# Performance work log

Measured on AMD Instinct MI355X. Metric: run time of the kernel, lower is better.

The kernel has to match this reference:

```python
"""One inference step of a 1-layer hybrid decoder (Hymba-style parallel head groups).

Each layer does the following.
- h = RMSNorm(x). One combined input projection h @ w_in of shape (D_MODEL, 4096) produces the
  HGRN2 group [q | f | i | g] (4 x 512) and the retention group [q | k | v | g] (4 x 512).
- HGRN2 group (4 heads, expand dim 128). f = lb + (1-lb)*sigmoid(W_f h) and k = 1 - f.
  The state update is S_t = diag(f_t) S_{t-1} + k_t i_t^T and the readout is o_t = S_t^T q_t.
  The readout then gets a per-head RMSNorm and a swish output gate.
- Retention group (4 heads, qk dim 128, v dim 128). Rotary positions are applied to q and k.
  Each head has a fixed decay gamma_h = 1 - 2^(-5-h), giving S_t = gamma S_{t-1} + k_t v_t^T
  and o_t = S_t^T q_t. The readout gets a per-head group norm and a swish gate.
- The two groups are concatenated (1024 wide) and passed through one output projection w_out;
  the result is added to the residual.
- h = RMSNorm(x), then up = h @ w_ffn_in of shape (2*D_FF). A causal depthwise conv of width 3
  over positions is applied to up, then u, g = split and the block output is
  (silu(g) * u) @ w_ffn_out, added to the residual.
- A final RMSNorm is applied after the last layer.
Both recurrences are computed chunkwise; within a chunk the decay is exact per token, so every
token reads exactly the state after itself (per-token causal).

Inputs:
  x_prompt (BATCH, SEQ, D_MODEL), positions 0..SEQ-1, starting from zero state.
  x_sample (DEC_BATCH, DEC_SEQ, D_MODEL), positions PAST_LEN..PAST_LEN+DEC_SEQ-1.
  state_hgrn (DEPTH, DEC_BATCH, H_A, DK_A, DV_A)
  state_ret  (DEPTH, DEC_BATCH, H_B, DK_B, DV_B)
  state_conv (DEPTH, DEC_BATCH, CONV_W-1, 2*D_FF): last 2 up-projected rows.
Returns (y_prompt, y_sample, new_hgrn_prompt, new_ret_prompt, new_conv_prompt,
         new_hgrn_sample, new_ret_sample, new_conv_sample):
  y_prompt (BATCH, SEQ, D_MODEL), y_sample (DEC_BATCH, DEC_SEQ, D_MODEL)
  new_hgrn_* (DEPTH, B, H_A, DK_A, DV_A), new_ret_* (DEPTH, B, H_B, DK_B, DV_B),
  new_conv_* (DEPTH, B, CONV_W-1, 2*D_FF), with B = BATCH or DEC_BATCH.
"""
import jax, jax.numpy as jnp
from jax import lax

D_MODEL = 1024
BATCH = 8
SEQ = 2048
DEPTH = 1
DEC_BATCH = 128
DEC_SEQ = 8
PAST_LEN = 16384

MIX_WIDTH = D_MODEL
A_WIDTH = MIX_WIDTH // 2
B_WIDTH = MIX_WIDTH - A_WIDTH
H_A = 4
DK_A = A_WIDTH // H_A
DV_A = A_WIDTH // H_A
H_B = 4
DK_B = B_WIDTH // H_B
DV_B = B_WIDTH // H_B
IN_WIDTH = 4 * A_WIDTH + 4 * B_WIDTH
D_FF = 2816
CONV_W = 3
CHUNK = 64
ROPE_BASE = 10000.0
EPS = 1e-6


F32 = jnp.float32


def _rmsnorm(x, w):
    xf = x.astype(F32)
    return xf * lax.rsqrt(jnp.mean(xf * xf, axis=-1, keepdims=True) + EPS) * w.astype(F32)


def _groupnorm(x, w):
    xf = x.astype(F32)
    mu = jnp.mean(xf, axis=-1, keepdims=True)
    xc = xf - mu
    return xc * lax.rsqrt(jnp.mean(xc * xc, axis=-1, keepdims=True) + EPS) * w.astype(F32)


def _heads(a, h):
    return a.reshape(a.shape[0], a.shape[1], h, -1)


def _rope(x, pos):
    half = x.shape[-1] // 2
    inv = 1.0 / (ROPE_BASE ** (jnp.arange(half, dtype=F32) / half))
    ang = pos.astype(F32)[:, None] * inv[None, :]
    cos = jnp.cos(ang)[None, :, None, :]
    sin = jnp.sin(ang)[None, :, None, :]
    x1, x2 = x[..., :half], x[..., half:]
    return jnp.concatenate([x1 * cos - x2 * sin, x1 * sin + x2 * cos], axis=-1)


def _chunk_len(t):
    return CHUNK if t % CHUNK == 0 else t


def _to_chunks(a, c):
    nb, nt, h, d = a.shape
    return a.reshape(nb, nt // c, c, h, d).transpose(1, 0, 3, 2, 4)


def _from_chunks(a):
    n, nb, h, c, d = a.shape
    return a.transpose(1, 0, 3, 2, 4).reshape(nb, n * c, h, d)


def _hgrn2_chunked(q, k, log_f, v, s0):
    """S_t = diag(f_t) S_{t-1} + k_t v_t^T, o_t = S_t^T q_t. q,k,log_f (B,T,H,DK); v (B,T,H,DV)."""
    c = _chunk_len(q.shape[1])
    mask = jnp.tril(jnp.ones((c, c), dtype=bool))[:, :, None]

    def step(S, inp):
        qq, kk, gg, vv = inp
        b = jnp.cumsum(gg, axis=2)
        rel = b[:, :, :, None, :] - b[:, :, None, :, :]
        dec = jnp.where(mask, jnp.exp(jnp.where(mask, rel, 0.0)), 0.0)
        scores = jnp.einsum('bhtd,bhsd,bhtsd->bhts', qq, kk, dec)
        o = (jnp.einsum('bhts,bhsv->bhtv', scores, vv)
             + jnp.einsum('bhtd,bhdv->bhtv', qq * jnp.exp(b), S))
        b_last = b[:, :, -1:, :]
        S_new = (jnp.exp(b_last[:, :, 0, :])[..., None] * S
                 + jnp.einsum('bhsd,bhsv->bhdv', kk * jnp.exp(b_last - b), vv))
        return S_new, o

    S, o = lax.scan(step, s0, (_to_chunks(q, c), _to_chunks(k, c), _to_chunks(log_f, c), _to_chunks(v, c)))
    return _from_chunks(o), S


def _retention_chunked(q, k, v, s0, log_gamma):
    """S_t = gamma S_{t-1} + k_t v_t^T, o_t = S_t^T q_t, per-head scalar gamma."""
    c = _chunk_len(q.shape[1])
    idx = jnp.arange(c, dtype=F32)
    rel = idx[:, None] - idx[None, :]
    causal = rel >= 0
    lg = log_gamma[:, None, None]
    dec = jnp.where(causal[None], jnp.exp(jnp.where(causal, rel, 0.0)[None] * lg), 0.0)
    inner = jnp.exp((idx + 1.0)[None, :] * log_gamma[:, None])[..., None]
    sdec = jnp.exp((c - 1.0 - idx)[None, :] * log_gamma[:, None])[..., None]
    cdec = jnp.exp(c * log_gamma)[:, None, None]

    def step(S, inp):
        qq, kk, vv = inp
        scores = jnp.einsum('bhtd,bhsd->bhts', qq, kk) * dec
        o = jnp.einsum('bhts,bhsv->bhtv', scores, vv) + jnp.einsum('bhtd,bhdv->bhtv', qq, S) * inner
        S_new = cdec * S + jnp.einsum('bhsd,bhsv->bhdv', kk * sdec, vv)
        return S_new, o

    S, o = lax.scan(step, s0, (_to_chunks(q, c), _to_chunks(k, c), _to_chunks(v, c)))
    return _from_chunks(o), S


def _token_mix(h, pos, s_a, s_b, w_in, lb, norm_a, norm_b, w_out):
    nb, nt, _ = h.shape
    proj = h @ w_in
    A, Bw = A_WIDTH, B_WIDTH
    qa, fa, ia, ga, qb, kb, vb, gb = jnp.split(
        proj, [A, 2 * A, 3 * A, 4 * A, 4 * A + Bw, 4 * A + 2 * Bw, 4 * A + 3 * Bw], axis=-1)
    lbh = lb.reshape(H_A, DK_A)
    f = lbh + (1.0 - lbh) * jax.nn.sigmoid(_heads(fa.astype(F32), H_A))
    oa, s_a_new = _hgrn2_chunked(_heads(qa.astype(F32), H_A), 1.0 - f, jnp.log(f),
                                 _heads(ia.astype(F32), H_A), s_a.astype(F32))
    oa = _rmsnorm(oa, norm_a) * jax.nn.silu(_heads(ga.astype(F32), H_A))
    log_gamma = jnp.log1p(-jnp.exp2(-5.0 - jnp.arange(H_B, dtype=F32)))
    qr = _rope(_heads(qb.astype(F32), H_B), pos)
    kr = _rope(_heads(kb.astype(F32), H_B), pos) * (DK_B ** -0.5)
    ob, s_b_new = _retention_chunked(qr, kr, _heads(vb.astype(F32), H_B), s_b.astype(F32), log_gamma)
    ob = _groupnorm(ob, norm_b) * jax.nn.silu(_heads(gb.astype(F32), H_B))
    o = jnp.concatenate([oa.reshape(nb, nt, A), ob.reshape(nb, nt, Bw)], axis=-1).astype(h.dtype)
    return o @ w_out, s_a_new, s_b_new


def _conv_ffn(h, buf, w_up, conv_w, conv_b, w_down):
    nt = h.shape[1]
    up = h @ w_up
    ext = jnp.concatenate([buf.astype(up.dtype), up], axis=1)
    c = conv_b + sum(ext[:, j:j + nt] * conv_w[j] for j in range(CONV_W))
    u, g = jnp.split(c, 2, axis=-1)
    return (jax.nn.silu(g) * u) @ w_down, ext[:, nt:]


def _trunk(x, pos, s_a, s_b, s_c, w_norm1, w_in, hgrn_lb, hgrn_norm_w, ret_norm_w, w_out,
           w_norm2, w_ffn_in, conv_w, conv_b, w_ffn_out, w_norm_f):
    lb_all = jnp.cumsum(jax.nn.softmax(hgrn_lb.astype(F32), axis=0), axis=0)
    na, nbs, nc = [], [], []
    for l in range(DEPTH):
        h = _rmsnorm(x, w_norm1[l]).astype(x.dtype)
        mix, sa, sb = _token_mix(h, pos, s_a[l], s_b[l], w_in[l], lb_all[l], hgrn_norm_w[l],
                                 ret_norm_w[l], w_out[l])
        x = x + mix
        h = _rmsnorm(x, w_norm2[l]).astype(x.dtype)
        ff, sc = _conv_ffn(h, s_c[l], w_ffn_in[l], conv_w[l], conv_b[l], w_ffn_out[l])
        x = x + ff
        na.append(sa); nbs.append(sb); nc.append(sc)
    y = _rmsnorm(x, w_norm_f).astype(x.dtype)
    return (y, jnp.stack(na).astype(x.dtype), jnp.stack(nbs).astype(x.dtype),
            jnp.stack(nc).astype(x.dtype))


def setup_inputs(seed: int = 0) -> dict:
    key = jax.random.key(seed)
    ks = jax.random.split(key, 20)
    nrm = jax.random.normal
    return {
        "x_prompt": nrm(ks[0], (BATCH, SEQ, D_MODEL), F32),
        "x_sample": nrm(ks[1], (DEC_BATCH, DEC_SEQ, D_MODEL), F32),
        "state_hgrn": 0.3 * nrm(ks[2], (DEPTH, DEC_BATCH, H_A, DK_A, DV_A), F32),
        "state_ret": 0.3 * nrm(ks[3], (DEPTH, DEC_BATCH, H_B, DK_B, DV_B), F32),
        "state_conv": nrm(ks[4], (DEPTH, DEC_BATCH, CONV_W - 1, 2 * D_FF), F32),
        "w_norm1": 1.0 + 0.02 * nrm(ks[5], (DEPTH, D_MODEL), F32),
        "w_in": nrm(ks[6], (DEPTH, D_MODEL, IN_WIDTH), F32) * D_MODEL ** -0.5,
        "hgrn_lb": 0.1 * nrm(ks[7], (DEPTH + 1, A_WIDTH), F32),
        "hgrn_norm_w": 1.0 + 0.02 * nrm(ks[8], (DEPTH, DV_A), F32),
        "ret_norm_w": 1.0 + 0.02 * nrm(ks[9], (DEPTH, DV_B), F32),
        "w_out": nrm(ks[10], (DEPTH, MIX_WIDTH, D_MODEL), F32) * MIX_WIDTH ** -0.5,
        "w_norm2": 1.0 + 0.02 * nrm(ks[11], (DEPTH, D_MODEL), F32),
        "w_ffn_in": nrm(ks[12], (DEPTH, D_MODEL, 2 * D_FF), F32) * D_MODEL ** -0.5,
        "conv_w": nrm(ks[13], (DEPTH, CONV_W, 2 * D_FF), F32) * CONV_W ** -0.5,
        "conv_b": 0.02 * nrm(ks[14], (DEPTH, 2 * D_FF), F32),
        "w_ffn_out": nrm(ks[15], (DEPTH, D_FF, D_MODEL), F32) * D_FF ** -0.5,
        "w_norm_f": 1.0 + 0.02 * nrm(ks[16], (D_MODEL,), F32),
    }


def reference(x_prompt, x_sample, state_hgrn, state_ret, state_conv, w_norm1, w_in, hgrn_lb,
              hgrn_norm_w, ret_norm_w, w_out, w_norm2, w_ffn_in, conv_w, conv_b, w_ffn_out,
              w_norm_f):
    nbp, ntp, _ = x_prompt.shape
    nts = x_sample.shape[1]
    pos_p = jnp.arange(ntp, dtype=jnp.int32)
    pos_s = PAST_LEN + jnp.arange(nts, dtype=jnp.int32)
    z_a = jnp.zeros((DEPTH, nbp, H_A, DK_A, DV_A), F32)
    z_b = jnp.zeros((DEPTH, nbp, H_B, DK_B, DV_B), F32)
    z_c = jnp.zeros((DEPTH, nbp, CONV_W - 1, 2 * D_FF), x_prompt.dtype)
    y_prompt, ha_p, rb_p, cv_p = _trunk(
        x_prompt, pos_p, z_a, z_b, z_c, w_norm1, w_in, hgrn_lb, hgrn_norm_w, ret_norm_w, w_out,
        w_norm2, w_ffn_in, conv_w, conv_b, w_ffn_out, w_norm_f)
    y_sample, ha_s, rb_s, cv_s = _trunk(
        x_sample, pos_s, state_hgrn, state_ret, state_conv, w_norm1, w_in, hgrn_lb, hgrn_norm_w,
        ret_norm_w, w_out, w_norm2, w_ffn_in, conv_w, conv_b, w_ffn_out, w_norm_f)
    return (y_prompt, y_sample, ha_p, rb_p, cv_p, ha_s, rb_s, cv_s)
```

## Files before the change

### kernel.hip

```cpp
#include <hip/hip_runtime.h>
#include <cstdio>
#include <cstdint>
namespace pg8 {
#define PG8_LAS __attribute__((address_space(3)))
typedef unsigned short bf16_t;
typedef short bf16x8 __attribute__((ext_vector_type(8)));
typedef float f32x4 __attribute__((ext_vector_type(4)));
typedef unsigned u32x4 __attribute__((ext_vector_type(4)));
typedef unsigned u32x2 __attribute__((ext_vector_type(2)));
constexpr int BM = 256, BK = 64, HALF = 128, HTB = HALF * BK * 2  , STAGE_BYTES = 8 * HTB, NXCD = 8, WGM = 8;

__host__ __device__ __forceinline__ int lds_byte(int r, int c) { const int st = (r >> 4) * 2 + (c >> 5), rr = r & 15, cc = c & 31, ob = rr * 64 + cc * 2; return st * 1024 + (ob ^ (((ob >> 9) & 1) << 5)); }
__host__ __device__ __forceinline__ void stage_rc(int b, int& R, int& C) { const int st = b / 1024, sb = b % 1024, swz = sb ^ (((sb >> 9) & 1) << 5); R = (st >> 1) * 16 + swz / 64; C = (st & 1) * 32 + (swz % 64) / 2; }
__host__ __device__ __forceinline__ int perm32(int rho) { const int n = rho >> 4, i = rho & 15; return 8 * (i >> 2) + 4 * n + (i & 3); }

struct Unit { int pm, pn; };
struct Gemm { const bf16_t* A; const bf16_t* Bt; int M, N, K; };

struct StaticOrder {
    int nM, nN, nwg, G, c;
    __host__ __device__ void init(int M, int N, int G_, int c_) { nM = M / BM; nN = N / BM; nwg = nM * nN; G = G_; c = c_; }
    __host__ __device__ bool next(int i, Unit& u) const {
        const long L = (long)i * G + c; if (L >= nwg) return false;
        int wgid = (int)L; { const int q = nwg / NXCD, r = nwg % NXCD, xcd = wgid % NXCD, off = wgid / NXCD; wgid = (xcd < r ? xcd * (q + 1) : r * (q + 1) + (xcd - r) * q) + off; }
// ... 82 lines not shown
                unsigned Qp[4][4], Kp[4][4];
#pragma unroll
                for (int cpair = 0; cpair < 4; ++cpair) {
                    float qo[2][4], ko[2][4];
#pragma unroll
                    for (int cc = 0; cc < 2; ++cc) { const int c = 2 * cpair + cc, n = c >> 2, e = c & 3;
                        float lf[4], kk[4];
#pragma unroll
                        for (int m = 0; m < 4; ++m) { const float fa = acc[ai][1][m][n][e] * r[ai][m]; const float f = lbv[c] + (1.0f - lbv[c]) * fsigmoid(fa); lf[m] = flog2(f); kk[m] = 1.0f - f; }
                        if (!smp) {
#pragma unroll
                            for (int m = 0; m < 4; ++m) {
#pragma unroll
                                for (int d = 1; d < 16; d <<= 1) { const float t = __shfl_up(lf[m], d, 16); if (fr >= d) lf[m] += t; } }
                            float carry = 0.f;
#pragma unroll
                            for (int m = 0; m < 4; ++m) { lf[m] += carry; carry = __shfl(lf[m], 15, 16); }
                            if (fr == 15) DVP[((size_t)((u.pm * 4 + ai * 2 + wr) * 4 + hp)) * 128 + cp + c] = fexp2(lf[3]);
                        } else {
#pragma unroll
                            for (int m = 0; m < 4; ++m) {
#pragma unroll
                                for (int d = 1; d < 8; d <<= 1) { const float t = __shfl_up(lf[m], d, 8); if ((fr & 7) >= d) lf[m] += t; }
                                if ((fr & 7) == 7) { const int seq = (u.pm - 64) * 32 + ai * 16 + wr * 8 + m * 2 + (fr >> 3); DVS[((size_t)(seq * 4 + hp)) * 128 + cp + c] = fexp2(lf[m]); } }
                        }
#pragma unroll
                        for (int m = 0; m < 4; ++m) { const float eb = fexp2(lf[m]); qo[cc][m] = acc[ai][0][m][n][e] * r[ai][m] * eb; ko[cc][m] = kk[m] * frcp(eb); }
                    }
#pragma unroll
                    for (int m = 0; m < 4; ++m) { Qp[m][cpair] = cvt_pk_bf16(qo[0][m], qo[1][m]); Kp[m][cpair] = cvt_pk_bf16(ko[0][m], ko[1][m]); }
                }
#pragma unroll
                for (int m = 0; m < 4; ++m) { bf16_t* rowp = base + (size_t)(ai * HALF + m * 16) * 4096;
                    u32x4 w; w.x = Qp[m][0]; w.y = Qp[m][1]; w.z = Qp[m][2]; w.w = Qp[m][3]; *(u32x4*)rowp = w;
                    u32x4 k; k.x = Kp[m][0]; k.y = Kp[m][1]; k.z = Kp[m][2]; k.w = Kp[m][3]; *(u32x4*)(rowp + HALF) = k; }
            }
        } else {
            const int h = hp - 4; const float lg = flog2(1.0f - fexp2(-5.0f - (float)h));
            const bool isk = wc >= 2; const int j0 = cp & 63;
            bf16_t* obase = RB + (size_t)row0 * 4096 + u.pn * BM + (isk ? 128 : 0) + j0;
#pragma unroll
            for (int ai = 0; ai < 2; ++ai)
#pragma unroll
                for (int m = 0; m < 4; ++m) { const int row = row0 + ai * HALF + m * 16; const int p = smp ? 2048 + (row & 7) : (row & 2047), tau = smp ? (row & 7) : (row & 63);
                    const float dec = fexp2((float)(tau + 1) * lg); const float sc = (isk ? 0.08838834764831845f * frcp(dec) : dec) * r[ai][m];
                    const f32x4* tp = (const f32x4*)(ROPE + ((size_t)p * 64 + j0) * 2); const f32x4 t0 = tp[0], t1 = tp[1], t2 = tp[2], t3 = tp[3];
                    const float cs[8] = {t0[0], t0[2], t1[0], t1[2], t2[0], t2[2], t3[0], t3[2]}, sn[8] = {t0[1], t0[3], t1[1], t1[3], t2[1], t2[3], t3[1], t3[3]};
                    float o1[8], o2[8];
#pragma unroll
                    for (int c = 0; c < 8; ++c) { const float x1 = acc[ai][0][m][c >> 2][c & 3] * sc, x2 = acc[ai][1][m][c >> 2][c & 3] * sc; o1[c] = x1 * cs[c] - x2 * sn[c]; o2[c] = x1 * sn[c] + x2 * cs[c]; }
                    bf16_t* rowp = obase + (size_t)(ai * HALF + m * 16) * 4096;
                    u32x4 w; w.x = cvt_pk_bf16(o1[0], o1[1]); w.y = cvt_pk_bf16(o1[2], o1[3]); w.z = cvt_pk_bf16(o1[4], o1[5]); w.w = cvt_pk_bf16(o1[6], o1[7]); *(u32x4*)rowp = w;
                    u32x4 k; k.x = cvt_pk_bf16(o2[0], o2[1]); k.y = cvt_pk_bf16(o2[2], o2[3]); k.z = cvt_pk_bf16(o2[4], o2[5]); k.w = cvt_pk_bf16(o2[6], o2[7]); *(u32x4*)(rowp + 64) = k; }
        }
    }
};
template <class Epi, class Sched, bool ALIGN_EPI = false, bool SP2 = false, bool ABLK = false>
__device__ __forceinline__ void gemm_phase(PG8_LAS unsigned char* lds, const Gemm g, const Sched& S, const Epi& E) {
    int tid = threadIdx.x; asm volatile("" : "+v"(tid));
    const int wid = __builtin_amdgcn_readfirstlane(tid >> 6), lane = tid & 63, wr = wid >> 2, wc = wid & 3, fr = lane & 15, fq = lane >> 4;
    const int K = g.K, nt = K / BK;
    unsigned voffA[2], voffB[2];
#pragma unroll
    for (int i = 0; i < 2; ++i) { int R, C; stage_rc(tid * 16 + i * 8192, R, C); const int Rb = Epi::PERM ? ((R & ~31) + perm32(R & 31)) : R;
        voffA[i] = ABLK ? (unsigned)(((R >> 4) * (K >> 3) + (C >> 3)) * 256 + (R & 15) * 16) : (unsigned)(R * K + C) * 2u; voffB[i] = (unsigned)(Rb * K + C) * 2u; }
    const size_t kstep = (size_t)(BK * 2), kstepA = ABLK ? (size_t)(BK / 8) * 256 : kstep;
    const size_t hstep = (size_t)HALF * K * 2;
    const size_t tstep = 2 * hstep;
    const unsigned ldsw = (unsigned)wid * 1024u;
    const int aoff = lds_byte(wr * 64 + fr, fq * 8), boff = lds_byte(wc * 32 + fr, fq * 8);
#define PG8_SA(b, h) (((b) * 2 + (h)) * HTB)
#define PG8_SB(b, h) ((4 + (b) * 2 + (h)) * HTB)
#define PG8_STAGE(bufoff, gbase, voff) do { _Pragma("unroll") for (int _i = 0; _i < 2; ++_i) \
        __builtin_amdgcn_global_load_lds((const unsigned*)((const char*)(gbase) + (voff)[_i]), (PG8_LAS unsigned*)(lds + (bufoff) + ldsw + _i * 8192), 16, 0, 0); } while (0)
#define PG8_LDA(dst, b, h) do { _Pragma("unroll") for (int m = 0; m < 4; ++m) _Pragma("unroll") for (int k = 0; k < 2; ++k) dst[m][k] = *(const PG8_LAS bf16x8*)(lds + PG8_SA(b, h) + aoff + m * 2048 + k * 1024); } while (0)
#define PG8_LDB(dst, b, h) do { _Pragma("unroll") for (int n = 0; n < 2; ++n) _Pragma("unroll") for (int k = 0; k < 2; ++k) dst[n][k] = *(const PG8_LAS bf16x8*)(lds + PG8_SB(b, h) + boff + n * 2048 + k * 1024); } while (0)
#define PG8_MMA(ai, bj, At, Bt) do { __builtin_amdgcn_s_setprio(1); _Pragma("unroll") for (int m = 0; m < 4; ++m) _Pragma("unroll") for (int n = 0; n < 2; ++n) _Pragma("unroll") for (int k = 0; k < 2; ++k) \
        acc[ai][bj][m][n] = __builtin_amdgcn_mfma_f32_16x16x32_bf16(Bt[n][k], At[m][k], acc[ai][bj][m][n], 0, 0, 0); __builtin_amdgcn_s_setprio(0); } while (0)
#define PG8_WAIT_V(n) asm volatile("s_waitcnt vmcnt(" #n ")" ::: "memory")
#define PG8_WAIT_L(n) asm volatile("s_waitcnt lgkmcnt(" #n ")" ::: "memory")
#define PG8_BAR __builtin_amdgcn_s_barrier()
#define PG8_SCHED __builtin_amdgcn_sched_barrier(0)
    Unit cur, nxt; int ui = 0;
    if (!S.next(0, cur)) return;
    f32x4 acc[2][2][4][2];
#pragma unroll
    for (int a = 0; a < 2; ++a)
#pragma unroll
        for (int b = 0; b < 2; ++b)
#pragma unroll
            for (int m = 0; m < 4; ++m)
#pragma unroll
                for (int n = 0; n < 2; ++n) acc[a][b][m][n] = (f32x4){0.f, 0.f, 0.f, 0.f};
    bf16x8 At[4][2], B0[2][2], B1[2][2];
    const char* cA = (const char*)g.A + (size_t)cur.pm * tstep; const char* cB = (const char*)g.Bt + (size_t)cur.pn * tstep;
    S.a_ready(cur);
    if constexpr (SP2) {
        PG8_STAGE(PG8_SB(0, 0), cB, voffB); PG8_STAGE(PG8_SB(0, 1), cB + hstep, voffB); PG8_STAGE(PG8_SA(0, 0), cA, voffA); PG8_STAGE(PG8_SA(0, 1), cA + hstep, voffA);
        if (wr == 1) PG8_BAR;
        PG8_WAIT_V(2); PG8_BAR;
        PG8_STAGE(PG8_SB(1, 0), cB + kstep, voffB); PG8_STAGE(PG8_SA(1, 0), cA + kstepA, voffA); PG8_STAGE(PG8_SB(1, 1), cB + hstep + kstep, voffB);
        PG8_WAIT_V(6); PG8_BAR;
    } else {
        PG8_STAGE(PG8_SB(0, 0), cB, voffB); PG8_STAGE(PG8_SA(0, 0), cA, voffA); PG8_STAGE(PG8_SB(0, 1), cB + hstep, voffB); PG8_STAGE(PG8_SA(0, 1), cA + hstep, voffA);
        if (wr == 1) PG8_BAR;
        PG8_WAIT_V(4); PG8_BAR;
// ... 21 lines not shown
            } else {
            PG8_LDB(B0, 0, 0); PG8_SCHED; PG8_LDA(At, 0, 0); PG8_STAGE(PG8_SA(1, 1), a1 + hstep, voffA);
            PG8_WAIT_L(8); PG8_BAR; PG8_WAIT_L(0); PG8_MMA(0, 0, At, B0); PG8_BAR; PG8_SCHED;
            PG8_LDB(B1, 0, 1); PG8_STAGE(PG8_SB(0, 0), b2, voffB);
            PG8_BAR; PG8_WAIT_L(0); PG8_MMA(0, 1, At, B1); PG8_BAR;
            PG8_LDA(At, 0, 1); PG8_STAGE(PG8_SA(0, 0), a2, voffA);
            PG8_BAR; PG8_WAIT_L(0); PG8_MMA(1, 0, At, B0); PG8_BAR; PG8_SCHED;
            PG8_STAGE(PG8_SB(0, 1), b2 + hstep, voffB);
            PG8_WAIT_V(6); PG8_BAR; PG8_MMA(1, 1, At, B1); PG8_BAR;
            PG8_LDB(B0, 1, 0); PG8_SCHED; PG8_LDA(At, 1, 0); PG8_STAGE(PG8_SA(0, 1), a2 + hstep, voffA);
            PG8_WAIT_L(8); PG8_BAR; PG8_WAIT_L(0); PG8_MMA(0, 0, At, B0); PG8_BAR; PG8_SCHED;
            PG8_LDB(B1, 1, 1); PG8_STAGE(PG8_SB(1, 0), b3, voffB);
            PG8_BAR; PG8_WAIT_L(0); PG8_MMA(0, 1, At, B1); PG8_BAR;
            PG8_LDA(At, 1, 1); PG8_STAGE(PG8_SA(1, 0), a3, voffA);
            PG8_BAR; PG8_WAIT_L(0); PG8_MMA(1, 0, At, B0); PG8_BAR; PG8_SCHED;
            PG8_STAGE(PG8_SB(1, 1), b3 + hstep, voffB);
            PG8_WAIT_V(6); PG8_BAR; PG8_MMA(1, 1, At, B1); PG8_BAR;
            }
        }
        if constexpr (ALIGN_EPI) { if (wr == 0) PG8_BAR; }
        if constexpr (!Epi::AFTER_DRAIN) { E(acc, cur, wr, wc, fr, fq); S.done(cur); }
        if (!has_next) break;
#pragma unroll
        for (int a = 0; a < 2; ++a)
#pragma unroll
            for (int b = 0; b < 2; ++b)
#pragma unroll
                for (int m = 0; m < 4; ++m)
#pragma unroll
                    for (int n = 0; n < 2; ++n) acc[a][b][m][n] = (f32x4){0.f, 0.f, 0.f, 0.f};
        cur = nxt; cA = nA; cB = nB; ++ui;
        if constexpr (ALIGN_EPI) { if (wr == 1) PG8_BAR; }
    }
    PG8_WAIT_V(0);
    if constexpr (!ALIGN_EPI) { if (wr == 0) PG8_BAR; }
    PG8_BAR;
    if constexpr (Epi::AFTER_DRAIN) { E.fused(acc, cur, wr, wc, fr, fq, lds, wid, lane); S.done(cur); }
#undef PG8_SA
#undef PG8_SB
#undef PG8_STAGE
#undef PG8_LDA
#undef PG8_LDB
#undef PG8_MMA
#undef PG8_WAIT_V
#undef PG8_WAIT_L
#undef PG8_BAR
#undef PG8_SCHED
}
}
constexpr int NWAVES = 8;
constexpr int D = 1024, MP = 16384, MS = 1024, M = MP + MS;
constexpr int TP = 2048, NBP = 8, TS = 8, NBS = 128, PAST = 16384;
constexpr int INW = 4096, DFF = 2816, UPW = 5632, HD = 128, NH = 4;
constexpr int NHALF = 2, UPH_W = UPW / NHALF;
constexpr size_t MiB = 1u << 20, KiB = 1024;
constexpr size_t WS_CTL = 0, CTL_ZERO_BYTES = 320 * KiB;
constexpr size_t WS_SS2 = 64 * KiB, WS_SS3 = 192 * KiB;
constexpr size_t WS_WIN = 1 * MiB, WS_WOUT = 9 * MiB, WS_WUP = 11 * MiB, WS_WDN = 22 * MiB;
constexpr size_t WS_ROPE = 28 * MiB;
constexpr size_t WS_SS1 = 30 * MiB;
constexpr size_t WS_LB = 30 * MiB + 96 * KiB;
constexpr size_t WS_DVP = 30 * MiB + 128 * KiB;
constexpr size_t WS_DVS = 30 * MiB + 640 * KiB;
constexpr size_t WS_XB = 32 * MiB;
constexpr size_t WS_PROJ = 66 * MiB;
constexpr size_t WS_OHAT = 202 * MiB;
constexpr size_t WS_UPH = 66 * MiB, WS_ACT = 160 * MiB;
constexpr size_t WS_END = 256 * MiB;
static_assert(WS_WDN + (size_t)D * DFF * 2 <= WS_ROPE && WS_ROPE + 2056 * 64 * 8 <= WS_SS1 && WS_SS1 + M * 4 <= WS_XB && WS_XB + (size_t)M * D * 2 <= WS_PROJ, "ws map 1");
static_assert(WS_PROJ + (size_t)M * INW * 2 <= WS_OHAT && WS_OHAT + (size_t)M * D * 2 <= WS_END && WS_UPH + (size_t)M * UPH_W * 2 <= WS_ACT && WS_ACT + (size_t)M * DFF * 2 <= WS_END, "ws map 2");
constexpr int CW_TMO = 0, CW_CODE = 1, CW_BAR = 4096;
constexpr int RING_OFF = 0, RING_BYTES = 131072;
constexpr int LDSCTL_OFF = RING_BYTES, MISC_OFF = LDSCTL_OFF + 320;
constexpr int LDS_BYTES = 163840;
constexpr int RQK_OFF = 0, RV_OFF = 98304, RP_OFF = MISC_OFF + 128, RP_STRIDE = 144, RP_BYTES = 64 * RP_STRIDE, RSTAT_OFF = RP_OFF + 2 * RP_BYTES, RSTAT_BYTES = 4096, RDVEC_OFF = RSTAT_OFF + 2 * RSTAT_BYTES, R_END = RDVEC_OFF + 1536;
static_assert(RP_OFF % 16 == 0 && R_END <= LDS_BYTES, "LDS map");
#define GAS __attribute__((address_space(1)))
#define LAS __attribute__((address_space(3)))
typedef unsigned short bf16;
typedef unsigned v4u __attribute__((ext_vector_type(4)));
typedef unsigned v2u __attribute__((ext_vector_type(2)));
typedef float f32x4 __attribute__((ext_vector_type(4)));
typedef GAS unsigned gu32;
#define RLX_AGENT __ATOMIC_RELAXED, __HIP_MEMORY_SCOPE_AGENT
#define LDS_WAIT() asm volatile("s_waitcnt lgkmcnt(0)" ::: "memory")
#define VM_WAIT() asm volatile("s_waitcnt vmcnt(0)" ::: "memory")
__device__ __forceinline__ unsigned f2bf(float f) { unsigned u = __builtin_bit_cast(unsigned, f); return (u + 0x7fffu + ((u >> 16) & 1u)) >> 16; }
__device__ __forceinline__ unsigned pk2(float lo, float hi) { return f2bf(lo) | (f2bf(hi) << 16); }
__device__ __forceinline__ float bf2f(unsigned short h) { return __builtin_bit_cast(float, (unsigned)h << 16); }
__device__ __forceinline__ float bflo(unsigned w) { return __builtin_bit_cast(float, w << 16); }
__device__ __forceinline__ float bfhi(unsigned w) { return __builtin_bit_cast(float, w & 0xffff0000u); }

#define XB_TMO      128
#define XB_XCNT(j)  (256  + 64 * (j))
#define XB_XSUB(j)  (1280 + 64 * (j))
#define XB_XGEN(j)  (2304 + 64 * (j))
#define XB_TOP      3328
#define XB_TOPGEN   3392
#define XCD_BAR_WORDS 3456
#define XB_SPIN_CAP (1u << 18)

__device__ __forceinline__ unsigned xb_ld(unsigned* p)              { return __hip_atomic_load(p, __ATOMIC_RELAXED, __HIP_MEMORY_SCOPE_AGENT); }
__device__ __forceinline__ unsigned xb_add(unsigned* p, unsigned v) { return __hip_atomic_fetch_add(p, v, __ATOMIC_RELAXED, __HIP_MEMORY_SCOPE_AGENT); }
__device__ __forceinline__ unsigned xb_xcc_id() { return (unsigned)__builtin_amdgcn_s_getreg((3 << 11) | 20) & 0xFu; }
#define XB_SPIN(cond, bar) do { unsigned _sp = 0; while (cond) { __builtin_amdgcn_s_sleep(1); \
    if ((++_sp & 255u) == 0u) { if (xb_ld(&(bar)[XB_TMO])) break; if (_sp > XB_SPIN_CAP) { atomicAdd(&(bar)[XB_TMO], 1u); break; } } } } while (0)

struct XcdBarrier {
    unsigned* bar; unsigned x;
    volatile LAS unsigned* st;
};

__device__ __forceinline__ XcdBarrier xcd_barrier_post(unsigned* bar, volatile LAS unsigned* st) {
    XcdBarrier b; b.bar = bar; b.x = xb_xcc_id(); b.st = st;
    if (threadIdx.x == 0) (void)xb_add(&bar[XB_XCNT(b.x)], 1u);
    return b;
}
__device__ __forceinline__ void xcd_barrier_complete(unsigned* bar, unsigned x, unsigned& nloc, unsigned& nx) {
    const unsigned G = gridDim.x * gridDim.y * gridDim.z;
    unsigned sum, cnt, mine, sp = 0u;
    for (;;) {
        sum = 0u; cnt = 0u; mine = 0u;
#pragma unroll
// ... 236 lines not shown
          const int row0_ = REC_ROW0(c);
          char* ob = (char*)OHAT + ((size_t)(row0_ >> 4) * 128 + (RET ? 64 : 0) + REC_HEAD(c) * 16) * 256 + (SMP ? (row0_ & 8) * 16 : 0);
          if (SMP && c16 >= 8) ob = (char*)dummy;
#pragma unroll
          for (int ti = 0; ti < NT; ++ti) {
              const f32x4 a2 = *(const LAS f32x4*)(st + 512 + (16 * ti + c16) * 8), b2 = *(const LAS f32x4*)(st + 512 + (16 * ti + c16) * 8 + 4);
              const float m2 = ((a2[0] + a2[1]) + (a2[2] + a2[3])) + ((b2[0] + b2[1]) + (b2[2] + b2[3])); float mu = 0.f, rs;
              if (RET) { const f32x4 a1 = *(const LAS f32x4*)(st + (16 * ti + c16) * 8), b1 = *(const LAS f32x4*)(st + (16 * ti + c16) * 8 + 4);
                  mu = (((a1[0] + a1[1]) + (a1[2] + a1[3])) + ((b1[0] + b1[1]) + (b1[2] + b1[3]))) * (1.0f / HD); rs = __builtin_amdgcn_rsqf(fmaxf(m2 * (1.0f / HD) - mu * mu, 0.f) + 1e-6f); }
              else rs = __builtin_amdgcn_rsqf(m2 * (1.0f / HD) + 1e-6f);
              const f32x4 o = (O[ti] - mu) * rs * nw;
              v2u ow; ow.x = pg8::cvt_pk_bf16(o[0] * bflo(pg[ti].x), o[1] * bfhi(pg[ti].x)); ow.y = pg8::cvt_pk_bf16(o[2] * bflo(pg[ti].y), o[3] * bfhi(pg[ti].y));
              if (ABL_ON(2)) *(v2u*)(ob + (size_t)ti * (128 * 256) + ooff) = ow; } }
    }
    if (!SMP) {
#pragma unroll
        for (int i = 0; i < 8; ++i)
#pragma unroll
            for (int r = 0; r < 4; ++r) s_out[(size_t)(16 * i + 4 * g + r) * HD + 16 * w + c16] = S[i][r];
    }
    RBAR();
#undef ABL_ON
#undef REC_ROW0
#undef REC_UB
#undef REC_HEAD
#undef REC_LOADQK
#undef REC_STOREQK
#undef REC_LOADV
#undef REC_STOREV
#undef REC_LOADG
#undef REC_LOADS
#undef REC_PTILE
#undef REC_PHASE1
}

struct Args { const float* in[17]; float* out; unsigned char* ws; };
__global__ void __launch_bounds__(NWAVES * 64, 2) hyb_fwd(Args args) {
    extern __shared__ __attribute__((aligned(16))) unsigned char lds_raw[];
    LAS unsigned char* lds = (LAS unsigned char*)lds_raw;
    volatile LAS unsigned* MISC = (volatile LAS unsigned*)(lds + MISC_OFF);
    const int tid = threadIdx.x, lane = tid & 63, wave = __builtin_amdgcn_readfirstlane(tid >> 6);
    const int G = gridDim.x; const int bx = blockIdx.x; const int vcu = (G % 8 == 0) ? (bx % 8) * (G / 8) + bx / 8 : bx;
    unsigned char* ws = args.ws;
    gu32* ctl = (gu32*)(ws + WS_CTL);
    const float* x_prompt = args.in[0]; const float* x_sample = args.in[1]; const float* state_hgrn = args.in[2]; const float* state_ret = args.in[3]; const float* state_conv = args.in[4];
    const float* w_norm1 = args.in[5]; const float* w_in = args.in[6]; const float* hgrn_lb = args.in[7]; const float* hgrn_norm_w = args.in[8]; const float* ret_norm_w = args.in[9];
    const float* w_out = args.in[10]; const float* w_norm2 = args.in[11]; const float* w_ffn_in = args.in[12]; const float* conv_w = args.in[13]; const float* conv_b = args.in[14];
    const float* w_ffn_out = args.in[15]; const float* w_norm_f = args.in[16];
    float* out_y = args.out;
    float* out_hgp = out_y + (size_t)M * D; float* out_rtp = out_hgp + (size_t)NBP * NH * HD * HD; float* out_cvp = out_rtp + (size_t)NBP * NH * HD * HD;
    float* out_hgs = out_cvp + (size_t)NBP * 2 * UPW; float* out_rts = out_hgs + (size_t)NBS * NH * HD * HD; float* out_cvs = out_rts + (size_t)NBS * NH * HD * HD;
    bf16* WIN = (bf16*)(ws + WS_WIN); bf16* WOUT = (bf16*)(ws + WS_WOUT); bf16* WUP = (bf16*)(ws + WS_WUP); bf16* WDN = (bf16*)(ws + WS_WDN);
    float2* ROPE = (float2*)(ws + WS_ROPE); float* LBT = (float*)(ws + WS_LB); float* DVP = (float*)(ws + WS_DVP); float* DVS = (float*)(ws + WS_DVS); float* SS1 = (float*)(ws + WS_SS1); float* SS2 = (float*)(ws + WS_SS2); float* SS3 = (float*)(ws + WS_SS3);
    bf16* XB = (bf16*)(ws + WS_XB); bf16* PROJ = (bf16*)(ws + WS_PROJ); bf16* OHAT = (bf16*)(ws + WS_OHAT); bf16* UPH = (bf16*)(ws + WS_UPH); bf16* ACT = (bf16*)(ws + WS_ACT);

    for (int u = tid; u < (LDS_BYTES - LDSCTL_OFF) / 4; u += NWAVES * 64) ((LAS unsigned*)(lds + LDSCTL_OFF))[u] = 0u;
    __syncthreads();
    XcdBarrier bar = xcd_barrier_post((unsigned*)(ctl + CW_BAR), MISC + 8);
    const int gw = vcu * NWAVES + wave, NGW = G * NWAVES;

#if PH_MASK & 1
    _Pragma("unroll") for (int rep_ = 0; rep_ < REPS(0); ++rep_) {
    {
        LAS float* scr = (LAS float*)(lds + RING_OFF + wave * 16384);
        constexpr int I_IN = (D / 64) * (INW / 32), I_OUT = (D / 64) * (D / 32), I_UP = (D / 64) * (UPW / 32), I_DN = (DFF / 64) * (D / 32);
        constexpr int NITEMS = I_IN + I_OUT + I_UP + I_DN;
        for (int it = gw; it < NITEMS; it += NGW) {
            int r = it;
            if (r < I_IN) { p0_transpose_item<2>(w_in, D, INW, WIN, w_norm1, scr, r, lane); continue; } r -= I_IN;
            if (r < I_OUT) { p0_transpose_item<0>(w_out, D, D, WOUT, nullptr, scr, r, lane); continue; } r -= I_OUT;
            if (r < I_UP) { p0_transpose_item<1>(w_ffn_in, D, UPW, WUP, w_norm2, scr, r, lane); continue; } r -= I_UP;
            p0_transpose_item<0>(w_ffn_out, DFF, D, WDN, nullptr, scr, r, lane);
        }
        for (int m = gw; m < M; m += NGW) x_row_to_bf16(m < MP ? x_prompt + (size_t)m * D : x_sample + (size_t)(m - MP) * D, XB + (size_t)m * D, SS1 + m, lane);
        if (bx == 0) { const float a0 = hgrn_lb[tid], a1 = hgrn_lb[512 + tid]; const float mx = fmaxf(a0, a1), e0 = expf(a0 - mx), e1 = expf(a1 - mx); LBT[tid] = e0 / (e0 + e1); }
        for (int i = vcu * 512 + tid; i < 2056 * 64; i += G * 512) {
            const int p = i >> 6, j = i & 63; const int pos = p < 2048 ? p : PAST + (p - 2048);
            const double inv = exp2(-(double)j * (13.287712379549449 / 64.0));
            float c, s; sincos_acc((double)pos * inv, c, s); ROPE[i] = make_float2(c, s);
        }
    }
    xcd_barrier(bar);

    }
#endif
#if PH_MASK & 2
    _Pragma("unroll") for (int rep_ = 0; rep_ < REPS(1); ++rep_) {
    {
        pg8::Gemm g{XB, WIN, M, INW, D}; pg8::StaticOrder S; S.init(M, INW, G, bx);
        pg8::EpiPrep E{PROJ, SS1, LBT, (const float*)ROPE, DVP, DVS};
        pg8::gemm_phase<pg8::EpiPrep, pg8::StaticOrder, true, true>(lds + RING_OFF, g, S, E);
    }
    xcd_barrier(bar);

    }
#endif
#if PH_MASK & 4
    _Pragma("unroll") for (int rep_ = 0; rep_ < REPS(2); ++rep_) {
    {
        if (bx < 64) { if (rep_ == 0) {
            const int b = (bx >> 2) & 7, h = bx & 3;
            if (bx < 32) rec_core<false, false>(lds, PROJ, DVP, hgrn_norm_w, nullptr, out_hgp + (size_t)(b * 4 + h) * HD * HD, OHAT, (bf16*)SS1, h, b, 0, 32);
            else rec_core<true, false>(lds, PROJ, DVP, ret_norm_w, nullptr, out_rtp + (size_t)(b * 4 + h) * HD * HD, OHAT, (bf16*)SS1, h, b, 0, 32);
        } else if (REP_SEL & 1) {
            const int b = (bx >> 2) & 7, h = bx & 3; float* sdum = (float*)(ws + 236 * MiB) + (size_t)bx * HD * HD;
            if (bx < 32) rec_core<false, false, REP_ABL>(lds, PROJ, DVP, hgrn_norm_w, nullptr, sdum, XB, (bf16*)SS1, h, b, 0, 32);
            else rec_core<true, false, REP_ABL>(lds, PROJ, DVP, ret_norm_w, nullptr, sdum, XB, (bf16*)SS1, h, b, 0, 32);
        } } else if (rep_ == 0 || (REP_SEL & 2)) {
            const int idx = bx - 64, nw_ = G - 64;
            const int cnt = idx < 512 ? (512 - idx + nw_ - 1) / nw_ : 0;
            if (cnt > 0) { rec_core<false, true>(lds, PROJ, DVS, hgrn_norm_w, state_hgrn, out_hgs, OHAT, (bf16*)SS1, 0, idx, nw_, cnt);
                           rec_core<true, true>(lds, PROJ, DVS, ret_norm_w, state_ret, out_rts, OHAT, (bf16*)SS1, 0, idx, nw_, cnt); }
        }
    }
    xcd_barrier(bar);

    }
#endif
#if PH_MASK & 8
    {
        pg8::Gemm g{OHAT, WOUT, M, D, D}; pg8::StaticOrder S; S.init(M, D, G, bx);
        pg8::EpiResF32 E{x_prompt, x_sample, out_y, XB, SS2};
        pg8::gemm_phase<pg8::EpiResF32, pg8::StaticOrder, true, true, true>(lds + RING_OFF, g, S, E);
    }
    xcd_barrier(bar);

#endif
#if PH_MASK & 16
    _Pragma("unroll") for (int rep_ = 0; rep_ < REPS(4); ++rep_) {
    for (int half = 0; half < NHALF; ++half) {
        {
            pg8::Gemm g{XB, WUP + (size_t)half * UPH_W * D, M, UPH_W, D}; pg8::StaticOrder S; S.init(M, UPH_W, G, bx);
            pg8::EpiScaleBf16 E{UPH, UPH_W, SS2};
            pg8::gemm_phase<pg8::EpiScaleBf16, pg8::StaticOrder, true, true>(lds + RING_OFF, g, S, E);
        }
        xcd_barrier(bar);
        for (int i = vcu * 512 + tid; i < M * 176; i += G * 512) {
            const int row = i / 176, g8 = i - row * 176, pnl = g8 >> 4, c8 = (g8 & 15) * 8, ch = (half * 11 + pnl) * 128 + c8;
            const bool smp = row >= MP; const int rr = smp ? row - MP : row, T = smp ? TS : TP, b = smp ? rr >> 3 : rr >> 11, t = rr & (T - 1);
            float cu[8], cg[8];
#pragma unroll
            for (int e = 0; e < 8; ++e) { cu[e] = conv_b[ch + e]; cg[e] = conv_b[DFF + ch + e]; }
#pragma unroll
            for (int j = 0; j < 3; ++j) {
                const int tt = t - 2 + j; float eu[8], eg[8];
                if (tt >= 0) { const bf16* p = UPH + (size_t)(row - 2 + j) * UPH_W + pnl * 256 + c8; const v4u a = *(const v4u*)p, bb = *(const v4u*)(p + 128);
#pragma unroll
                    for (int e = 0; e < 4; ++e) { eu[2 * e] = bflo(a[e]); eu[2 * e + 1] = bfhi(a[e]); eg[2 * e] = bflo(bb[e]); eg[2 * e + 1] = bfhi(bb[e]); } }
                else if (smp) { const float* p = state_conv + (size_t)(b * 2 + tt + 2) * UPW + ch;
#pragma unroll
                    for (int e = 0; e < 8; ++e) { eu[e] = p[e]; eg[e] = p[DFF + e]; } }
                else {
#pragma unroll
                    for (int e = 0; e < 8; ++e) { eu[e] = 0.f; eg[e] = 0.f; } }
#pragma unroll
                for (int e = 0; e < 8; ++e) { cu[e] = fmaf(conv_w[j * UPW + ch + e], eu[e], cu[e]); cg[e] = fmaf(conv_w[j * UPW + DFF + ch + e], eg[e], cg[e]); }
                if (j == 2 && t >= T - 2) { float* cs = (smp ? out_cvs : out_cvp) + (size_t)(b * 2 + (t - (T - 2))) * UPW + ch;
#pragma unroll
                    for (int e = 0; e < 8; ++e) { cs[e] = eu[e]; cs[DFF + e] = eg[e]; } }
            }
            v4u o;
#pragma unroll
            for (int e = 0; e < 4; ++e) o[e] = pk2(silu_f(cg[2 * e]) * cu[2 * e], silu_f(cg[2 * e + 1]) * cu[2 * e + 1]);
            *(v4u*)(ACT + (size_t)row * DFF + ch) = o;
        }
        xcd_barrier(bar);
    }

    }
#endif
#if PH_MASK & 32
    {
        pg8::Gemm g{ACT, WDN, M, D, DFF}; pg8::StaticOrder S; S.init(M, D, G, bx);
        pg8::EpiResF32 E{out_y, out_y + (size_t)MP * D, out_y, nullptr, SS3};
        pg8::gemm_phase<pg8::EpiResF32, pg8::StaticOrder, true, true>(lds + RING_OFF, g, S, E);
    }
    xcd_barrier(bar);

#endif
#if PH_MASK & 64
    for (int m = gw; m < M; m += NGW) {
        const float r = 1.0f / sqrtf(SS3[m] * (1.0f / D) + 1e-6f);
        GAS f32x4* xr = (GAS f32x4*)(out_y + (size_t)m * D) + lane; const GAS f32x4* wf = (const GAS f32x4*)w_norm_f + lane;
#pragma unroll
        for (int j = 0; j < 4; ++j) { const f32x4 v = xr[64 * j], w = wf[64 * j]; xr[64 * j] = v * r * w; }
    }
#endif
}

extern "C" void kernel_launch(void* const* d_in, const int* in_sizes, int n_in, void* d_out, int out_size, void* d_ws, size_t ws_size, hipStream_t stream) {
    static int grid = 0;
    if (grid == 0) {
        if (n_in != 17 || ws_size < WS_END) { fprintf(stderr, "kernel_launch: unexpected inputs (n_in %d, ws %zu); nothing launched\n", n_in, ws_size); grid = -1; return; }
        int dev = 0, cus = 0, per_cu = 0;
        if (hipGetDevice(&dev) != hipSuccess || hipDeviceGetAttribute(&cus, hipDeviceAttributeMultiprocessorCount, dev) != hipSuccess) { grid = -1; return; }
        if (hipFuncSetAttribute((const void*)hyb_fwd, hipFuncAttributeMaxDynamicSharedMemorySize, LDS_BYTES) != hipSuccess) { fprintf(stderr, "kernel_launch: hipFuncSetAttribute failed\n"); grid = -1; return; }
        if (hipOccupancyMaxActiveBlocksPerMultiprocessor(&per_cu, (const void*)hyb_fwd, NWAVES * 64, LDS_BYTES) != hipSuccess || per_cu < 1)
            fprintf(stderr, "kernel_launch: note: occupancy query reports %d workgroups per CU\n", per_cu);
        (void)hipGetLastError();
        grid = cus;
    }
    if (grid < 0) return;
    if (hipMemsetAsync((char*)d_ws + WS_CTL, 0, CTL_ZERO_BYTES, stream) != hipSuccess) return;
    Args a{};
    for (int i = 0; i < 17; ++i) a.in[i] = (const float*)d_in[i];
    a.out = (float*)d_out; a.ws = (unsigned char*)d_ws;
    hipLaunchKernelGGL(hyb_fwd, dim3(grid), dim3(NWAVES * 64), LDS_BYTES, stream, a);
}
```

Measured before the change: 1.018 ms.

## Fuse causal depthwise conv and SiLU gating into FFN up-projection epilogue

The FFN up-projection GEMM now runs as a single full-width pass whose epilogue applies RMS scaling, the width-3 causal conv via DPP cross-lane shifts, and the silu gate, writing ACT directly. This removes the bf16 UPH intermediate, the separate conv pass and two grid barriers. Rows at 64-row block boundaries that need neighbours from other tiles are saved to a small fp32 RAW buffer and finished at the start of the down-projection phase. The cost is a more complex epilogue, some redundant boundary loads, and reliance on the weight row permutation to make consecutive tokens adjacent across lanes.

```diff
diff --git a/kernel.hip b/kernel.hip
--- a/kernel.hip
+++ b/kernel.hip
@@ -158,6 +158,64 @@
                     bf16_t* rowp = obase + (size_t)(ai * HALF + m * 16) * 4096;
                     u32x4 w; w.x = cvt_pk_bf16(o1[0], o1[1]); w.y = cvt_pk_bf16(o1[2], o1[3]); w.z = cvt_pk_bf16(o1[4], o1[5]); w.w = cvt_pk_bf16(o1[6], o1[7]); *(u32x4*)rowp = w;
                     u32x4 k; k.x = cvt_pk_bf16(o2[0], o2[1]); k.y = cvt_pk_bf16(o2[2], o2[3]); k.z = cvt_pk_bf16(o2[4], o2[5]); k.w = cvt_pk_bf16(o2[6], o2[7]); *(u32x4*)(rowp + 64) = k; }
+        }
+    }
+};
+
+template <int CTRL> __device__ __forceinline__ float dpp_keep(float oldv, float src) {
+    return __builtin_bit_cast(float, __builtin_amdgcn_update_dpp(__builtin_bit_cast(int, oldv), __builtin_bit_cast(int, src), CTRL, 0xf, 0xf, false)); }
+struct EpiConvAct {
+    static constexpr bool PERM = true, AFTER_DRAIN = false;
+    bf16_t* ACT; const float* ss; const float* cw; const float* cb; const float* sconv; float* RAW; float* cvp; float* cvs;
+    __device__ __forceinline__ void operator()(const f32x4 (&acc)[2][2][4][2], const Unit& u, int wr, int wc, int fr, int fq) const {
+        asm volatile("" : "+v"(fr), "+v"(fq));
+        const int row0 = u.pm * BM + wr * 64 + fr, cp = wc * 32 + 8 * fq;
+        const bool smp = u.pm >= 64;
+        float r[2][4];
+#pragma unroll
+        for (int ai = 0; ai < 2; ++ai)
+#pragma unroll
+            for (int m = 0; m < 4; ++m) r[ai][m] = __builtin_amdgcn_rsqf(ss[row0 + ai * HALF + m * 16] * (1.0f / 1024.0f) + RMS_EPS);
+#pragma unroll
+        for (int n = 0; n < 2; ++n) {
+            const int ch0 = u.pn * 128 + cp + 4 * n;
+            f32x4 wu[3], wg[3];
+#pragma unroll
+            for (int j = 0; j < 3; ++j) { wu[j] = *(const f32x4*)(cw + j * 5632 + ch0); wg[j] = *(const f32x4*)(cw + j * 5632 + 2816 + ch0); }
+            const f32x4 bu = *(const f32x4*)(cb + ch0), bg = *(const f32x4*)(cb + 2816 + ch0);
+#pragma unroll
+            for (int ai = 0; ai < 2; ++ai) {
+                f32x4 Up = {0.f, 0.f, 0.f, 0.f}, Gp = {0.f, 0.f, 0.f, 0.f};
+#pragma unroll
+                for (int m = 0; m < 4; ++m) {
+                    const int row = row0 + ai * HALF + m * 16;
+                    const f32x4 U = acc[ai][0][m][n] * r[ai][m], G = acc[ai][1][m][n] * r[ai][m];
+                    f32x4 u1, u2, g1, g2;
+#pragma unroll
+                    for (int e = 0; e < 4; ++e) {
+                        u1[e] = dpp_keep<0x111>(dpp_keep<0x121>(Up[e], Up[e]), U[e]); u2[e] = dpp_keep<0x112>(dpp_keep<0x122>(Up[e], Up[e]), U[e]);
+                        g1[e] = dpp_keep<0x111>(dpp_keep<0x121>(Gp[e], Gp[e]), G[e]); g2[e] = dpp_keep<0x112>(dpp_keep<0x122>(Gp[e], Gp[e]), G[e]); }
+                    if (smp) {
+                        const int t = fr & 7, seq = (u.pm - 64) * 32 + ai * 16 + wr * 8 + m * 2 + (fr >> 3);
+                        if (t < 2) { const float* sp = sconv + (size_t)(seq * 2) * 5632 + ch0;
+                            const f32x4 b1u = *(const f32x4*)(sp + 5632), b1g = *(const f32x4*)(sp + 5632 + 2816);
+                            if (t == 0) { u2 = *(const f32x4*)sp; g2 = *(const f32x4*)(sp + 2816); u1 = b1u; g1 = b1g; } else { u2 = b1u; g2 = b1g; } }
+                        if (t >= 6) { float* cp_ = cvs + (size_t)(seq * 2 + (t - 6)) * 5632 + ch0; *(f32x4*)cp_ = U; *(f32x4*)(cp_ + 2816) = G; }
+                    } else {
+                        const int blk = u.pm * 4 + ai * 2 + wr;
+                        if (m == 0 && fr < 2) { float* rp = RAW + (size_t)(blk * 4 + fr) * 5632 + u.pn * 256 + cp + 4 * n; *(f32x4*)rp = U; *(f32x4*)(rp + 128) = G; }
+                        if (m == 3 && fr >= 14) { float* rp = RAW + (size_t)(blk * 4 + fr - 12) * 5632 + u.pn * 256 + cp + 4 * n; *(f32x4*)rp = U; *(f32x4*)(rp + 128) = G;
+                            if ((blk & 31) == 31) { float* cp_ = cvp + (size_t)((blk >> 5) * 2 + (fr - 14)) * 5632 + ch0; *(f32x4*)cp_ = U; *(f32x4*)(cp_ + 2816) = G; } }
+                    }
+                    const f32x4 cu = bu + wu[0] * u2 + wu[1] * u1 + wu[2] * U, cg = bg + wg[0] * g2 + wg[1] * g1 + wg[2] * G;
+                    f32x4 a;
+#pragma unroll
+                    for (int e = 0; e < 4; ++e) a[e] = cg[e] * fsigmoid(cg[e]) * cu[e];
+                    u32x2 w; w.x = cvt_pk_bf16(a[0], a[1]); w.y = cvt_pk_bf16(a[2], a[3]);
+                    if (smp || m > 0 || fr >= 2) *(u32x2*)(ACT + (size_t)row * 2816 + ch0) = w;
+                    Up = U; Gp = G;
+                }
+            }
         }
     }
 };
@@ -285,7 +343,6 @@
 constexpr int D = 1024, MP = 16384, MS = 1024, M = MP + MS;
 constexpr int TP = 2048, NBP = 8, TS = 8, NBS = 128, PAST = 16384;
 constexpr int INW = 4096, DFF = 2816, UPW = 5632, HD = 128, NH = 4;
-constexpr int NHALF = 2, UPH_W = UPW / NHALF;
 constexpr size_t MiB = 1u << 20, KiB = 1024;
 constexpr size_t WS_CTL = 0, CTL_ZERO_BYTES = 320 * KiB;
 constexpr size_t WS_SS2 = 64 * KiB, WS_SS3 = 192 * KiB;
@@ -298,10 +355,10 @@
 constexpr size_t WS_XB = 32 * MiB;
 constexpr size_t WS_PROJ = 66 * MiB;
 constexpr size_t WS_OHAT = 202 * MiB;
-constexpr size_t WS_UPH = 66 * MiB, WS_ACT = 160 * MiB;
+constexpr size_t WS_RAW = 66 * MiB, WS_ACT = 160 * MiB;
 constexpr size_t WS_END = 256 * MiB;
 static_assert(WS_WDN + (size_t)D * DFF * 2 <= WS_ROPE && WS_ROPE + 2056 * 64 * 8 <= WS_SS1 && WS_SS1 + M * 4 <= WS_XB && WS_XB + (size_t)M * D * 2 <= WS_PROJ, "ws map 1");
-static_assert(WS_PROJ + (size_t)M * INW * 2 <= WS_OHAT && WS_OHAT + (size_t)M * D * 2 <= WS_END && WS_UPH + (size_t)M * UPH_W * 2 <= WS_ACT && WS_ACT + (size_t)M * DFF * 2 <= WS_END, "ws map 2");
+static_assert(WS_PROJ + (size_t)M * INW * 2 <= WS_OHAT && WS_OHAT + (size_t)M * D * 2 <= WS_END && WS_RAW + (size_t)(M / 64) * 4 * UPW * 4 <= WS_ACT && WS_ACT + (size_t)M * DFF * 2 <= WS_END, "ws map 2");
 constexpr int CW_TMO = 0, CW_CODE = 1, CW_BAR = 4096;
 constexpr int RING_OFF = 0, RING_BYTES = 131072;
 constexpr int LDSCTL_OFF = RING_BYTES, MISC_OFF = LDSCTL_OFF + 320;
@@ -644,7 +701,7 @@
     float* out_hgs = out_cvp + (size_t)NBP * 2 * UPW; float* out_rts = out_hgs + (size_t)NBS * NH * HD * HD; float* out_cvs = out_rts + (size_t)NBS * NH * HD * HD;
     bf16* WIN = (bf16*)(ws + WS_WIN); bf16* WOUT = (bf16*)(ws + WS_WOUT); bf16* WUP = (bf16*)(ws + WS_WUP); bf16* WDN = (bf16*)(ws + WS_WDN);
     float2* ROPE = (float2*)(ws + WS_ROPE); float* LBT = (float*)(ws + WS_LB); float* DVP = (float*)(ws + WS_DVP); float* DVS = (float*)(ws + WS_DVS); float* SS1 = (float*)(ws + WS_SS1); float* SS2 = (float*)(ws + WS_SS2); float* SS3 = (float*)(ws + WS_SS3);
-    bf16* XB = (bf16*)(ws + WS_XB); bf16* PROJ = (bf16*)(ws + WS_PROJ); bf16* OHAT = (bf16*)(ws + WS_OHAT); bf16* UPH = (bf16*)(ws + WS_UPH); bf16* ACT = (bf16*)(ws + WS_ACT);
+    bf16* XB = (bf16*)(ws + WS_XB); bf16* PROJ = (bf16*)(ws + WS_PROJ); bf16* OHAT = (bf16*)(ws + WS_OHAT); float* RAW = (float*)(ws + WS_RAW); bf16* ACT = (bf16*)(ws + WS_ACT);
 
     for (int u = tid; u < (LDS_BYTES - LDSCTL_OFF) / 4; u += NWAVES * 64) ((LAS unsigned*)(lds + LDSCTL_OFF))[u] = 0u;
     __syncthreads();
@@ -720,50 +777,39 @@
 #endif
 #if PH_MASK & 16
     _Pragma("unroll") for (int rep_ = 0; rep_ < REPS(4); ++rep_) {
-    for (int half = 0; half < NHALF; ++half) {
-        {
-            pg8::Gemm g{XB, WUP + (size_t)half * UPH_W * D, M, UPH_W, D}; pg8::StaticOrder S; S.init(M, UPH_W, G, bx);
-            pg8::EpiScaleBf16 E{UPH, UPH_W, SS2};
-            pg8::gemm_phase<pg8::EpiScaleBf16, pg8::StaticOrder, true, true>(lds + RING_OFF, g, S, E);
-        }
-        xcd_barrier(bar);
-        for (int i = vcu * 512 + tid; i < M * 176; i += G * 512) {
-            const int row = i / 176, g8 = i - row * 176, pnl = g8 >> 4, c8 = (g8 & 15) * 8, ch = (half * 11 + pnl) * 128 + c8;
-            const bool smp = row >= MP; const int rr = smp ? row - MP : row, T = smp ? TS : TP, b = smp ? rr >> 3 : rr >> 11, t = rr & (T - 1);
-            float cu[8], cg[8];
-#pragma unroll
-            for (int e = 0; e < 8; ++e) { cu[e] = conv_b[ch + e]; cg[e] = conv_b[DFF + ch + e]; }
-#pragma unroll
-            for (int j = 0; j < 3; ++j) {
-                const int tt = t - 2 + j; float eu[8], eg[8];
-                if (tt >= 0) { const bf16* p = UPH + (size_t)(row - 2 + j) * UPH_W + pnl * 256 + c8; const v4u a = *(const v4u*)p, bb = *(const v4u*)(p + 128);
-#pragma unroll
-                    for (int e = 0; e < 4; ++e) { eu[2 * e] = bflo(a[e]); eu[2 * e + 1] = bfhi(a[e]); eg[2 * e] = bflo(bb[e]); eg[2 * e + 1] = bfhi(bb[e]); } }
-                else if (smp) { const float* p = state_conv + (size_t)(b * 2 + tt + 2) * UPW + ch;
-#pragma unroll
-                    for (int e = 0; e < 8; ++e) { eu[e] = p[e]; eg[e] = p[DFF + e]; } }
-                else {
-#pragma unroll
-                    for (int e = 0; e < 8; ++e) { eu[e] = 0.f; eg[e] = 0.f; } }
-#pragma unroll
-                for (int e = 0; e < 8; ++e) { cu[e] = fmaf(conv_w[j * UPW + ch + e], eu[e], cu[e]); cg[e] = fmaf(conv_w[j * UPW + DFF + ch + e], eg[e], cg[e]); }
-                if (j == 2 && t >= T - 2) { float* cs = (smp ? out_cvs : out_cvp) + (size_t)(b * 2 + (t - (T - 2))) * UPW + ch;
-#pragma unroll
-                    for (int e = 0; e < 8; ++e) { cs[e] = eu[e]; cs[DFF + e] = eg[e]; } }
-            }
-            v4u o;
-#pragma unroll
-            for (int e = 0; e < 4; ++e) o[e] = pk2(silu_f(cg[2 * e]) * cu[2 * e], silu_f(cg[2 * e + 1]) * cu[2 * e + 1]);
-            *(v4u*)(ACT + (size_t)row * DFF + ch) = o;
-        }
-        xcd_barrier(bar);
-    }
-
-    }
+    {
+        pg8::Gemm g{XB, WUP, M, UPW, D}; pg8::StaticOrder S; S.init(M, UPW, G, bx);
+        pg8::EpiConvAct E{ACT, SS2, conv_w, conv_b, state_conv, RAW, out_cvp, out_cvs};
+        pg8::gemm_phase<pg8::EpiConvAct, pg8::StaticOrder, true, true>(lds + RING_OFF, g, S, E);
+    }
+    xcd_barrier(bar);
+    }
+
 #endif
 #if PH_MASK & 32
     {
         pg8::Gemm g{ACT, WDN, M, D, DFF}; pg8::StaticOrder S; S.init(M, D, G, bx);
+        {
+            pg8::Unit u0; const bool has = S.next(0, u0);
+            if (has && u0.pm < 64) {
+                for (int it = tid; it < 8 * 704; it += NWAVES * 64) {
+                    const int cgp = it % 704, kj = it / 704, k = kj >> 1, j = kj & 1, blk = u0.pm * 4 + k;
+                    const int tile = cgp >> 5, c4 = (cgp & 31) * 4, pcol = tile * 256 + c4, ch = tile * 128 + c4;
+                    const bool first = (blk & 31) == 0;
+                    const float* cur = RAW + (size_t)(blk * 4 + j) * UPW + pcol;
+                    const float* p1 = first ? cur : (j == 0 ? RAW + (size_t)((blk - 1) * 4 + 3) * UPW + pcol : RAW + (size_t)(blk * 4) * UPW + pcol);
+                    const float* p2 = first ? cur : (j == 0 ? RAW + (size_t)((blk - 1) * 4 + 2) * UPW + pcol : RAW + (size_t)((blk - 1) * 4 + 3) * UPW + pcol);
+                    if (first && j == 1) p1 = RAW + (size_t)(blk * 4) * UPW + pcol;
+                    const float z1 = (first && j == 0) ? 0.f : 1.f, z2 = first ? 0.f : 1.f;
+                    const f32x4 cu_ = *(const f32x4*)cur, cg_ = *(const f32x4*)(cur + 128), u1 = *(const f32x4*)p1 * z1, g1 = *(const f32x4*)(p1 + 128) * z1, u2 = *(const f32x4*)p2 * z2, g2 = *(const f32x4*)(p2 + 128) * z2;
+                    const f32x4 cu = *(const f32x4*)(conv_b + ch) + *(const f32x4*)(conv_w + ch) * u2 + *(const f32x4*)(conv_w + UPW + ch) * u1 + *(const f32x4*)(conv_w + 2 * UPW + ch) * cu_;
+                    const f32x4 cg = *(const f32x4*)(conv_b + DFF + ch) + *(const f32x4*)(conv_w + DFF + ch) * g2 + *(const f32x4*)(conv_w + UPW + DFF + ch) * g1 + *(const f32x4*)(conv_w + 2 * UPW + DFF + ch) * cg_;
+                    v2u ow; ow.x = pk2(silu_f(cg[0]) * cu[0], silu_f(cg[1]) * cu[1]); ow.y = pk2(silu_f(cg[2]) * cu[2], silu_f(cg[3]) * cu[3]);
+                    *(v2u*)(ACT + (size_t)(blk * 64 + j) * DFF + ch) = ow;
+                }
+            }
+            VM_WAIT(); __syncthreads();
+        }
         pg8::EpiResF32 E{out_y, out_y + (size_t)MP * D, out_y, nullptr, SS3};
         pg8::gemm_phase<pg8::EpiResF32, pg8::StaticOrder, true, true>(lds + RING_OFF, g, S, E);
     }
```

Result: faster. 959.4 us (-5.7%).
